# Kernel tuning notes

Measured on AMD Instinct MI355X. Metric: run time of the kernel, lower is better.

The kernel has to match this reference:

```python
import math
import jax
import jax.numpy as jnp
from jax import lax

D_MODEL = 2048
BATCH = 16
SEQ = 256
DEPTH = 2
DEC_BATCH = 2
DEC_SEQ = 1024
PAST_LEN = 256

GRID_W = 64
HEAD_DIM = 128
N_MIX_HEADS = D_MODEL // HEAD_DIM
HGRN_HEADS = N_MIX_HEADS // 4
HGRN_KDIM = 128
HGRN_VDIM = HEAD_DIM
GQA_Q_HEADS = (N_MIX_HEADS - HGRN_HEADS) // 2
GQA_KV_HEADS = GQA_Q_HEADS // 3
DIFF_HEADS = N_MIX_HEADS - HGRN_HEADS - GQA_Q_HEADS
DIFF_QK_DIM = HEAD_DIM // 2
DIFF_V_DIM = HEAD_DIM
HGRN_KW = HGRN_HEADS * HGRN_KDIM
HGRN_WIDTH = HGRN_HEADS * HGRN_VDIM
GQA_WIDTH = GQA_Q_HEADS * HEAD_DIM
DIFF_WIDTH = DIFF_HEADS * DIFF_V_DIM
MIX_WIDTH = HGRN_WIDTH + GQA_WIDTH + DIFF_WIDTH
SPLIT_SIZES = (HGRN_KW, HGRN_WIDTH, HGRN_WIDTH, HGRN_KW, HGRN_KW,
               GQA_Q_HEADS * HEAD_DIM, GQA_KV_HEADS * HEAD_DIM, GQA_KV_HEADS * HEAD_DIM,
               DIFF_HEADS * 2 * DIFF_QK_DIM, DIFF_HEADS * 2 * DIFF_QK_DIM, DIFF_HEADS * DIFF_V_DIM)
SPLIT_POINTS = tuple(sum(SPLIT_SIZES[:i + 1]) for i in range(len(SPLIT_SIZES) - 1))
IN_WIDTH = sum(SPLIT_SIZES)
FFN_DIM = ((8 * D_MODEL // 3 + 255) // 256) * 256
N_MOD = 9
Q_BLOCK = 128
HGRN_CHUNK = 64
ROPE_BASE = 10000.0
EPS = 1e-6


def rms_norm(x, g):
    xf = x.astype(jnp.float32)
    y = xf * lax.rsqrt(jnp.mean(xf * xf, axis=-1, keepdims=True) + EPS)
    return (y * g.astype(jnp.float32)).astype(x.dtype)


def axial_rope_tables(n_rows, dim):
    quarter = dim // 4
    rows = jnp.repeat(jnp.arange(n_rows), GRID_W)
    cols = jnp.tile(jnp.arange(GRID_W), n_rows)
    pos = jnp.stack([rows, cols], axis=-1).astype(jnp.float32)
    inv = ROPE_BASE ** (-jnp.arange(quarter, dtype=jnp.float32) / quarter)
    ang = pos[:, :, None] * inv
    return jnp.cos(ang), jnp.sin(ang)


def apply_axial_rope(x, cos, sin):
    dim = x.shape[-1]
    q = dim // 4
    xs = x.reshape(x.shape[:-1] + (2, 2, q))
    x1, x2 = xs[..., 0, :], xs[..., 1, :]
    bshape = (1, x.shape[1]) + (1,) * (x.ndim - 3) + (2, q)
    c = cos.reshape(bshape).astype(x.dtype)
    s = sin.reshape(bshape).astype(x.dtype)
    return jnp.stack([x1 * c - x2 * s, x2 * c + x1 * s], axis=-2).reshape(x.shape)


def sweep_query_blocks(block_fn, q):
    B, T = q.shape[0], q.shape[1]
    nb = T // Q_BLOCK
    qb = jnp.moveaxis(q.reshape((B, nb, Q_BLOCK) + q.shape[2:]), 1, 0)
    ob = lax.map(block_fn, qb)
    return jnp.moveaxis(ob, 0, 1).reshape((B, T) + ob.shape[3:])


def gqa_attend(q, k, v):
    B, _, Hq, Dh = q.shape
    Hkv = k.shape[2]
    G = Hq // Hkv
    scale = Dh ** -0.5

    def block(qb):
        qb = qb.reshape(B, Q_BLOCK, Hkv, G, Dh)
        s = jnp.einsum('bqhgd,bkhd->bhgqk', qb, k).astype(jnp.float32) * scale
        p = jax.nn.softmax(s, axis=-1).astype(v.dtype)
        return jnp.einsum('bhgqk,bkhd->bqhgd', p, v).reshape(B, Q_BLOCK, Hq * Dh)

    return sweep_query_blocks(block, q)


def diff_attend(q, k, v, lam, lam_init, sub_g):
    B, _, H, _, d = q.shape
    Dv = v.shape[-1]
    scale = d ** -0.5

    def block(qb):
        s = jnp.einsum('bqhcd,bkhcd->bhcqk', qb, k).astype(jnp.float32) * scale
        p = jax.nn.softmax(s, axis=-1)
        a = (p[:, :, 0] - lam * p[:, :, 1]).astype(v.dtype)
        o = jnp.einsum('bhqk,bkhe->bqhe', a, v)
        o = rms_norm(o, sub_g) * (1.0 - lam_init)
        return o.reshape(B, Q_BLOCK, H * Dv)

    return sweep_query_blocks(block, q)


def hgrn_lower_bounds(raw):
    p = jax.nn.softmax(raw.astype(jnp.float32), axis=0)
    cum = jnp.cumsum(p, axis=0)
    return cum - cum[0:1]


def hgrn_log_forget(z, lb):
    lbf = lb.astype(jnp.float32)
    return jnp.logaddexp(jnp.log(lbf), jnp.log1p(-lbf) + jax.nn.log_sigmoid(z.astype(jnp.float32)))


def hgrn_chunk_scan(q, k, v, logf, S0):
    B, T, H, _ = q.shape
    n = T // HGRN_CHUNK
    tri = jnp.tril(jnp.ones((HGRN_CHUNK, HGRN_CHUNK), dtype=bool))

    def to_chunks(a):
        return jnp.moveaxis(a.reshape(B, n, HGRN_CHUNK, H, a.shape[-1]), 1, 0)

    def step(S, inp):
        qc, kc, vc, lf = inp
        b = jnp.cumsum(lf, axis=1)
        b_last = b[:, -1]
        o_inter = jnp.einsum('bchk,bhkv->bchv', qc * jnp.exp(b), S)
        diff = b[:, :, None] - b[:, None, :]
        decay = jnp.exp(jnp.where(tri[None, :, :, None, None], diff, -jnp.inf))
        A = jnp.einsum('bthk,bshk,btshk->bhts', qc, kc, decay)
        o_intra = jnp.einsum('bhts,bshv->bthv', A, vc)
        S_new = jnp.exp(b_last)[..., None] * S + jnp.einsum(
            'bshk,bshv->bhkv', kc * jnp.exp(b_last[:, None] - b), vc)
        return S_new, o_inter + o_intra

    S_T, o = lax.scan(step, S0, (to_chunks(q), to_chunks(k), to_chunks(v), to_chunks(logf)))
    return jnp.moveaxis(o, 0, 1).reshape(B, T, H, v.shape[-1]), S_T


def hgrn_mixer(hq, hi, hg, hf_f, hf_b, lb, onorm_g, S0):
    B, T, _ = hq.shape
    f32 = jnp.float32
    q = jax.nn.silu(hq).reshape(B, T, HGRN_HEADS, HGRN_KDIM).astype(f32)
    v = hi.reshape(B, T, HGRN_HEADS, HGRN_VDIM).astype(f32)
    logf_f = hgrn_log_forget(hf_f, lb[0]).reshape(B, T, HGRN_HEADS, HGRN_KDIM)
    logf_b = hgrn_log_forget(hf_b, lb[1]).reshape(B, T, HGRN_HEADS, HGRN_KDIM)
    k_f = -jnp.expm1(logf_f)
    k_b = -jnp.expm1(logf_b)
    if S0 is None:
        S0_f = jnp.zeros((B, HGRN_HEADS, HGRN_KDIM, HGRN_VDIM), f32)
        S0_b = S0_f
    else:
        S0_f = S0[:, 0].astype(f32)
        S0_b = S0[:, 1].astype(f32)
    o_f, S_f = hgrn_chunk_scan(q, k_f, v, logf_f, S0_f)
    flip = lambda a: jnp.flip(a, axis=1)
    o_b, S_b = hgrn_chunk_scan(flip(q), flip(k_b), flip(v), flip(logf_b), S0_b)
    o = (o_f + flip(o_b)).astype(hq.dtype)
    o = rms_norm(o, onorm_g) * jax.nn.silu(hg).reshape(B, T, HGRN_HEADS, HGRN_VDIM)
    return o.reshape(B, T, HGRN_WIDTH), jnp.stack([S_f, S_b], axis=1).astype(hq.dtype)


def token_mixers(h, p, layer_idx, ctx, rope):
    B, T, _ = h.shape
    (hq, hi, hg, hff, hfb, gq, gk, gv, dq, dk, dv) = jnp.split(h @ p['w_in'], SPLIT_POINTS, axis=-1)
    o_h, S = hgrn_mixer(hq, hi, hg, hff, hfb, p['lb'], p['hgrn_onorm_g'],
                        None if ctx is None else ctx[4])
    q = rms_norm(gq.reshape(B, T, GQA_Q_HEADS, HEAD_DIM), p['gqa_qnorm_g'])
    k = rms_norm(gk.reshape(B, T, GQA_KV_HEADS, HEAD_DIM), p['gqa_knorm_g'])
    v = gv.reshape(B, T, GQA_KV_HEADS, HEAD_DIM)
    q2 = rms_norm(dq.reshape(B, T, DIFF_HEADS, 2, DIFF_QK_DIM), p['diff_qnorm_g'])
    k2 = rms_norm(dk.reshape(B, T, DIFF_HEADS, 2, DIFF_QK_DIM), p['diff_knorm_g'])
    v2 = dv.reshape(B, T, DIFF_HEADS, DIFF_V_DIM)
    lam_init = 0.8 - 0.6 * math.exp(-0.3 * layer_idx)
    lv = p['diff_lambda'].astype(jnp.float32)
    lam = jnp.exp(jnp.sum(lv[0] * lv[1])) - jnp.exp(jnp.sum(lv[2] * lv[3])) + lam_init
    if ctx is None:
        o_g = gqa_attend(q, k, v)
        o_d = diff_attend(q2, k2, v2, lam, lam_init, p['diff_subln_g'])
        new_ctx = (k, v, k2, v2, S)
    else:
        cos_g, sin_g, cos_d, sin_d = rope
        q = apply_axial_rope(q, cos_g, sin_g)
        k = apply_axial_rope(k, cos_g, sin_g)
        q2 = apply_axial_rope(q2, cos_d, sin_d)
        k2 = apply_axial_rope(k2, cos_d, sin_d)
        kc_g, vc_g, kc_d, vc_d = ctx[0], ctx[1], ctx[2], ctx[3]
        o_g = gqa_attend(q, jnp.concatenate([kc_g.astype(k.dtype), k], axis=1),
                         jnp.concatenate([vc_g.astype(v.dtype), v], axis=1))
        o_d = diff_attend(q2, jnp.concatenate([kc_d.astype(k2.dtype), k2], axis=1),
                          jnp.concatenate([vc_d.astype(v2.dtype), v2], axis=1),
                          lam, lam_init, p['diff_subln_g'])
        new_ctx = None
    out = jnp.concatenate([o_h, o_g, o_d], axis=-1) @ p['w_out']
    return out, new_ctx


def swiglu(h, wg, wu, wd):
    return (jax.nn.silu(h @ wg) * (h @ wu)) @ wd


def layer(x, cond, p, layer_idx, ctx, rope):
    mod = (jax.nn.silu(cond) @ p['w_mod'] + p['b_mod']).reshape(cond.shape[0], 1, N_MOD, D_MODEL)

    def mod_norm(x, j):
        shift, scale = mod[:, :, 3 * j], mod[:, :, 3 * j + 1]
        return rms_norm(x, p['norm_g'][j]) * (1.0 + scale) + shift

    x = x + mod[:, :, 2] * (0.5 * swiglu(mod_norm(x, 0), p['ffn_w_gate'][0], p['ffn_w_up'][0], p['ffn_w_down'][0]))
    m, new_ctx = token_mixers(mod_norm(x, 1), p, layer_idx, ctx, rope)
    x = x + mod[:, :, 5] * m
    x = x + mod[:, :, 8] * (0.5 * swiglu(mod_norm(x, 2), p['ffn_w_gate'][1], p['ffn_w_up'][1], p['ffn_w_down'][1]))
    return x, new_ctx


def setup_inputs(seed: int = 0) -> dict:
    key = jax.random.key(seed)
    ks = iter(jax.random.split(key, 32))
    f32 = jnp.float32
    nrm = lambda shape, s=1.0: jax.random.normal(next(ks), shape, f32) * s
    gain = lambda shape: 1.0 + 0.02 * jax.random.normal(next(ks), shape, f32)
    return {
        'x_prompt': nrm((BATCH, SEQ, D_MODEL)),
        'x_sample': nrm((DEC_BATCH, DEC_SEQ, D_MODEL)),
        'c': nrm((DEC_BATCH, D_MODEL)),
        'cache_gqa_k': nrm((DEC_BATCH, DEPTH, PAST_LEN, GQA_KV_HEADS, HEAD_DIM)),
        'cache_gqa_v': nrm((DEC_BATCH, DEPTH, PAST_LEN, GQA_KV_HEADS, HEAD_DIM)),
        'cache_diff_k': nrm((DEC_BATCH, DEPTH, PAST_LEN, DIFF_HEADS, 2, DIFF_QK_DIM)),
        'cache_diff_v': nrm((DEC_BATCH, DEPTH, PAST_LEN, DIFF_HEADS, DIFF_V_DIM)),
        'state_hgrn': nrm((DEC_BATCH, DEPTH, 2, HGRN_HEADS, HGRN_KDIM, HGRN_VDIM), 0.5),
        'c_ctx': nrm((D_MODEL,)),
        'w_mod': nrm((DEPTH, D_MODEL, N_MOD * D_MODEL), 0.5 * D_MODEL ** -0.5),
        'b_mod': nrm((DEPTH, N_MOD * D_MODEL), 0.02),
        'norm_g': gain((DEPTH, 3, D_MODEL)),
        'ffn_w_gate': nrm((DEPTH, 2, D_MODEL, FFN_DIM), D_MODEL ** -0.5),
        'ffn_w_up': nrm((DEPTH, 2, D_MODEL, FFN_DIM), D_MODEL ** -0.5),
        'ffn_w_down': nrm((DEPTH, 2, FFN_DIM, D_MODEL), FFN_DIM ** -0.5),
        'w_in': nrm((DEPTH, D_MODEL, IN_WIDTH), D_MODEL ** -0.5),
# ... rest of the reference not shown
```

## Files before the change

kernel.hip:

```cpp
#include <hip/hip_runtime.h>
#include <hip/hip_bf16.h>
#include <hip/hip_cooperative_groups.h>
#include <cstdio>
namespace cg = cooperative_groups;

#ifndef ONE_LAUNCH
#define ONE_LAUNCH 1
#endif

typedef __hip_bfloat16 bf16;
using bf16x8 = __attribute__((ext_vector_type(8))) short;
using f32x4 = __attribute__((ext_vector_type(4))) float;
#define DEVI __device__ __forceinline__

constexpr int D = 2048, MC = 4096, ML = 2048, M = 6144, FF = 5632, INW = 6144, NMODW = 18432;
constexpr int NT = 512;
constexpr int LDS_BYTES = 147456;
constexpr float EPS = 1e-6f;
constexpr size_t O_GK = 12582912, O_GV = 14680064, O_DK = 16777216, O_DV = 23068672, O_HS = 29360128;

constexpr size_t al(size_t x) { return (x + 255) & ~(size_t)255; }
constexpr size_t WS_CTL = 0;
constexpr size_t WS_BAR = 4096;
constexpr size_t WS_MOD = 4096 + 16384;
// ... 654 lines not shown
    m = mn;
    float ps = 0.f;
#pragma unroll
    for (int a = 0; a < 4; ++a)
#pragma unroll
      for (int j = 0; j < 4; ++j) { sc[a][j] = exp2f(sc[a][j] - mn); ps += sc[a][j]; }
    lsum = lsum * alpha + ps;
#pragma unroll
    for (int t = 0; t < 8; ++t)
#pragma unroll
      for (int j = 0; j < 4; ++j) o[t][j] *= alpha;
#pragma unroll
    for (int pp = 0; pp < 2; ++pp) {
      union { bf16x8 v; unsigned u[4]; } pb;
      pb.u[0] = pack2(sc[2 * pp][0], sc[2 * pp][1]); pb.u[1] = pack2(sc[2 * pp][2], sc[2 * pp][3]);
      pb.u[2] = pack2(sc[2 * pp + 1][0], sc[2 * pp + 1][1]); pb.u[3] = pack2(sc[2 * pp + 1][2], sc[2 * pp + 1][3]);
#pragma unroll
      for (int t = 0; t < 8; ++t) {
        bf16x8 vf = *(const bf16x8*)(vb + (t * 16 + fr) * 144 + pp * 64 + fq * 16);
        o[t] = __builtin_amdgcn_mfma_f32_16x16x32_bf16(vf, pb.v, o[t], 0, 0, 0);
      }
    }
    if (st + 1 < nst) {
      unsigned char* kw = g_lds + A_K0 + (cur ^ 1) * A_KB;
      unsigned char* vw = g_lds + A_V0 + (cur ^ 1) * A_VB;
#pragma unroll
      for (int i = 0; i < NKL; ++i) *(uint4*)(kw + klo[i]) = kr[i];
#pragma unroll
      for (int i = 0; i < 2; ++i) *(uint4*)(vw + vlo[i]) = vr[i];
    }
    __syncthreads();
  }
  lsum += __shfl_xor(lsum, 16);
  lsum += __shfl_xor(lsum, 32);
  float inv = 1.f / lsum;
#pragma unroll
  for (int t = 0; t < 8; ++t)
#pragma unroll
    for (int j = 0; j < 4; ++j) o[t][j] *= inv;
}

DEVI void attn_dual(const bf16* __restrict__ Qp, int qstride, const bf16* __restrict__ Kp, int kstride,
                    const bf16* __restrict__ Vt, int S, float scale_log2, f32x4 (&o0)[8], f32x4 (&o1)[8], int tid) {
  extern __shared__ __attribute__((aligned(16))) unsigned char g_lds[];
  const int lane = tid & 63, fr = lane & 15, fq = lane >> 4;
  bf16x8 qf[4];
#pragma unroll
  for (int ks = 0; ks < 4; ++ks) qf[ks] = *(const bf16x8*)(Qp + (size_t)fr * qstride + ks * 32 + fq * 8);
#pragma unroll
  for (int t = 0; t < 8; ++t) { o0[t] = f32x4{0.f, 0.f, 0.f, 0.f}; o1[t] = f32x4{0.f, 0.f, 0.f, 0.f}; }
  float m0 = -1e30f, l0 = 0.f, m1 = -1e30f, l1 = 0.f;
  int kgo[2], klo[2];
#pragma unroll
  for (int i = 0; i < 2; ++i) {
    int cidx = tid + i * NT, key = cidx >> 4, c8 = cidx & 15;
    int lrow = ((key >> 5) * 2 + ((key >> 2) & 1)) * 16 + ((key >> 3) & 3) * 4 + (key & 3);
    kgo[i] = key * kstride + c8 * 8;
    klo[i] = lrow * 272 + c8 * 16;
  }
  int vgo[2], vlo[2];
#pragma unroll
  for (int i = 0; i < 2; ++i) {
    int cidx = tid + i * NT, dv = cidx >> 3, c8 = cidx & 7;
    vgo[i] = dv * S + c8 * 8;
    vlo[i] = dv * 144 + c8 * 16;
  }
  uint4 kr0 = *(const uint4*)(Kp + kgo[0]), kr1 = *(const uint4*)(Kp + kgo[1]);
  uint4 vr0 = *(const uint4*)(Vt + vgo[0]), vr1 = *(const uint4*)(Vt + vgo[1]);
  *(uint4*)(g_lds + A_K0 + klo[0]) = kr0; *(uint4*)(g_lds + A_K0 + klo[1]) = kr1;
  *(uint4*)(g_lds + A_V0 + vlo[0]) = vr0; *(uint4*)(g_lds + A_V0 + vlo[1]) = vr1;
  __syncthreads();
  const int nst = S / 64;
  for (int st = 0; st < nst; ++st) {
    const int cur = st & 1;
    if (st + 1 < nst) {
      const bf16* kn = Kp + (size_t)(st + 1) * 64 * kstride;
      const bf16* vn = Vt + (st + 1) * 64;
      kr0 = *(const uint4*)(kn + kgo[0]); kr1 = *(const uint4*)(kn + kgo[1]);
      vr0 = *(const uint4*)(vn + vgo[0]); vr1 = *(const uint4*)(vn + vgo[1]);
    }
    const unsigned char* kb = g_lds + A_K0 + cur * A_KB;
    const unsigned char* vb = g_lds + A_V0 + cur * A_VB;
    f32x4 s0[4], s1[4];
#pragma unroll
    for (int a = 0; a < 4; ++a) {
      f32x4 a0 = f32x4{0.f, 0.f, 0.f, 0.f}, a1 = a0;
#pragma unroll
      for (int ks = 0; ks < 2; ++ks) {
        bf16x8 k0 = *(const bf16x8*)(kb + (a * 16 + fr) * 272 + ks * 64 + fq * 16);
        bf16x8 k1 = *(const bf16x8*)(kb + (a * 16 + fr) * 272 + (ks + 2) * 64 + fq * 16);
        a0 = __builtin_amdgcn_mfma_f32_16x16x32_bf16(k0, qf[ks], a0, 0, 0, 0);
        a1 = __builtin_amdgcn_mfma_f32_16x16x32_bf16(k1, qf[ks + 2], a1, 0, 0, 0);
      }
      s0[a] = a0; s1[a] = a1;
    }
    float x0 = -1e30f, x1 = -1e30f;
#pragma unroll
    for (int a = 0; a < 4; ++a)
#pragma unroll
      for (int j = 0; j < 4; ++j) {
        s0[a][j] *= scale_log2; x0 = fmaxf(x0, s0[a][j]);
        s1[a][j] *= scale_log2; x1 = fmaxf(x1, s1[a][j]);
      }
    x0 = fmaxf(x0, __shfl_xor(x0, 16)); x0 = fmaxf(x0, __shfl_xor(x0, 32));
    x1 = fmaxf(x1, __shfl_xor(x1, 16)); x1 = fmaxf(x1, __shfl_xor(x1, 32));
    const float n0 = fmaxf(m0, x0), n1 = fmaxf(m1, x1);
    const float al0 = exp2f(m0 - n0), al1 = exp2f(m1 - n1);
    m0 = n0; m1 = n1;
    float p0 = 0.f, p1 = 0.f;
#pragma unroll
    for (int a = 0; a < 4; ++a)
#pragma unroll
      for (int j = 0; j < 4; ++j) {
        s0[a][j] = exp2f(s0[a][j] - n0); p0 += s0[a][j];
        s1[a][j] = exp2f(s1[a][j] - n1); p1 += s1[a][j];
      }
    l0 = l0 * al0 + p0; l1 = l1 * al1 + p1;
#pragma unroll
    for (int t = 0; t < 8; ++t)
#pragma unroll
      for (int j = 0; j < 4; ++j) { o0[t][j] *= al0; o1[t][j] *= al1; }
#pragma unroll
    for (int pp = 0; pp < 2; ++pp) {
      typedef unsigned u32x4_t __attribute__((ext_vector_type(4)));
      const u32x4_t w0 = {pack2(s0[2 * pp][0], s0[2 * pp][1]), pack2(s0[2 * pp][2], s0[2 * pp][3]),
                          pack2(s0[2 * pp + 1][0], s0[2 * pp + 1][1]), pack2(s0[2 * pp + 1][2], s0[2 * pp + 1][3])};
      const u32x4_t w1 = {pack2(s1[2 * pp][0], s1[2 * pp][1]), pack2(s1[2 * pp][2], s1[2 * pp][3]),
                          pack2(s1[2 * pp + 1][0], s1[2 * pp + 1][1]), pack2(s1[2 * pp + 1][2], s1[2 * pp + 1][3])};
      struct { bf16x8 v; } b0 = {__builtin_bit_cast(bf16x8, w0)}, b1 = {__builtin_bit_cast(bf16x8, w1)};
#pragma unroll
      for (int t = 0; t < 8; ++t) {
        bf16x8 vf = *(const bf16x8*)(vb + (t * 16 + fr) * 144 + pp * 64 + fq * 16);
        o0[t] = __builtin_amdgcn_mfma_f32_16x16x32_bf16(vf, b0.v, o0[t], 0, 0, 0);
        o1[t] = __builtin_amdgcn_mfma_f32_16x16x32_bf16(vf, b1.v, o1[t], 0, 0, 0);
      }
    }
    if (st + 1 < nst) {
      unsigned char* kw = g_lds + A_K0 + (cur ^ 1) * A_KB;
      unsigned char* vw = g_lds + A_V0 + (cur ^ 1) * A_VB;
      *(uint4*)(kw + klo[0]) = kr0; *(uint4*)(kw + klo[1]) = kr1;
      *(uint4*)(vw + vlo[0]) = vr0; *(uint4*)(vw + vlo[1]) = vr1;
    }
    __syncthreads();
  }
  l0 += __shfl_xor(l0, 16); l0 += __shfl_xor(l0, 32);
  l1 += __shfl_xor(l1, 16); l1 += __shfl_xor(l1, 32);
  const float i0 = 1.f / l0, i1 = 1.f / l1;
#pragma unroll
  for (int t = 0; t < 8; ++t)
#pragma unroll
    for (int j = 0; j < 4; ++j) { o0[t][j] *= i0; o1[t][j] *= i1; }
}

DEVI void attn_item(int l, int ai) {
  P p; LOADP(ws); LOADP(dlam); LOADP(dsub);
  const int tid = otid(), lane = tid & 63, wave = tid >> 6, fr = lane & 15, fq = lane >> 4;
  bf16* MIX = (bf16*)(p.ws + WS_MIX);
  bool lat, diff; int b, h, qb;
  if (ai < 192) { lat = true; diff = ai < 96; int r = ai % 96; b = r / 48; h = (r % 48) / 8; qb = r % 8; }
  else { lat = false; int r = ai - 192; diff = r < 192; r = r % 192; b = r / 12; h = (r % 12) / 2; qb = r % 2; }
  const int S = lat ? 1280 : 256;
  const int rowbase = lat ? MC + b * 1024 : b * 256;
  const int q0 = qb * 128 + wave * 16;
  const size_t row = (size_t)rowbase + q0;
  const float LOG2E = 1.4426950408889634f;
  if (!diff) {
    const bf16* Q = (const bf16*)(p.ws + WS_QG) + row * 768 + h * 128;
    const int hk = h / 3;
    const bf16* K = lat ? (const bf16*)(p.ws + WS_KGL) + (size_t)b * 1280 * 256 + hk * 128
                        : (const bf16*)(p.ws + WS_KGC) + (size_t)b * 256 * 256 + hk * 128;
    const bf16* V = lat ? (const bf16*)(p.ws + WS_VGL) + (size_t)(b * 2 + hk) * 128 * 1280
                        : (const bf16*)(p.ws + WS_VGC) + (size_t)(b * 2 + hk) * 128 * 256;
    f32x4 o[8];
    attn_wave<128>(Q, 768, K, 256, V, S, 0.08838834764831845f * LOG2E, o, tid);
#pragma unroll
    for (int t = 0; t < 8; ++t) {
      uint2 w; w.x = pack2(o[t][0], o[t][1]); w.y = pack2(o[t][2], o[t][3]);
      *(uint2*)(MIX + (row + fr) * D + 512 + h * 128 + t * 16 + fq * 4) = w;
    }
  } else {
    const bf16* Q = (const bf16*)(p.ws + WS_QD) + row * 768 + h * 128;
    const bf16* K = lat ? (const bf16*)(p.ws + WS_KDL) + (size_t)b * 1280 * 768 + h * 128
                        : (const bf16*)(p.ws + WS_KDC) + (size_t)b * 256 * 768 + h * 128;
    const bf16* V = lat ? (const bf16*)(p.ws + WS_VDL) + (size_t)(b * 6 + h) * 128 * 1280
                        : (const bf16*)(p.ws + WS_VDC) + (size_t)(b * 6 + h) * 128 * 256;
    const float* lv = p.dlam + (size_t)l * 256;
    float d1 = wave_sum(lv[lane] * lv[64 + lane]);
    float d2 = wave_sum(lv[128 + lane] * lv[192 + lane]);
    float lam_init = 0.8f - 0.6f * expf(-0.3f * (float)l);
    float lam = expf(d1) - expf(d2) + lam_init;
    f32x4 o0[8], o1[8];
    attn_dual(Q, 768, K, 768, V, S, 0.125f * LOG2E, o0, o1, tid);
    float ss = 0.f;
#pragma unroll
    for (int t = 0; t < 8; ++t)
#pragma unroll
      for (int j = 0; j < 4; ++j) { o0[t][j] -= lam * o1[t][j]; ss += o0[t][j] * o0[t][j]; }
    ss += __shfl_xor(ss, 16);
    ss += __shfl_xor(ss, 32);
    float r = rsqrtf(ss * (1.f / 128.f) + EPS) * (1.f - lam_init);
    const float* sg = p.dsub + l * 128;
#pragma unroll
    for (int t = 0; t < 8; ++t) {
      float4 g4 = *(const float4*)(sg + t * 16 + fq * 4);
      uint2 w; w.x = pack2(o0[t][0] * r * g4.x, o0[t][1] * r * g4.y); w.y = pack2(o0[t][2] * r * g4.z, o0[t][3] * r * g4.w);
      *(uint2*)(MIX + (row + fr) * D + 1280 + h * 128 + t * 16 + fq * 4) = w;
    }
  }
}

constexpr int H_QD = 0;
constexpr int H_KD = H_QD + 64 * 136 * 2;
constexpr int H_KU = H_KD + 64 * 136 * 2;
constexpr int H_VT = H_KU + 128 * 72 * 2;
constexpr int H_ST = H_VT + 128 * 72 * 2;
constexpr int H_P = H_ST + 128 * 136 * 2;
constexpr int H_SEG = H_P + 64 * 72 * 2;
constexpr int H_BM = H_SEG + 4 * 128 * 4;
constexpr int H_END = H_BM + 4 * 128 * 4;
static_assert(H_END <= LDS_BYTES, "hgrn lds");

#define HGRN_FRONT(LOADQV) \
  float bb[16], kk[16]; \
  { const float* zp = PROJ + (size_t)(row0 + seg * 16) * INW + 1536 + dir * 512 + h * 128 + k; \
    const float* qp = PROJ + (size_t)(row0 + seg * 16) * INW + h * 128 + k; \
    const float* vp = qp + 512; \
    _Pragma("unroll") for (int i = 0; i < 16; ++i) { bb[i] = zp[(size_t)i * INW]; if (LOADQV) { qr[i] = qp[(size_t)i * INW]; vr[i] = vp[(size_t)i * INW]; } } \
    _Pragma("unroll") for (int i = 0; i < 16; ++i) { \
      float z = fminf(fmaxf(bb[i], -30.f), 30.f); \
      float ez = __expf(-z); \
      float sg = 1.f / (1.f + ez); \
      bb[i] = __logf(lbv + (1.f - lbv) * sg); \
      kk[i] = (1.f - lbv) * ez * sg; } } \
  if (!dir) { _Pragma("unroll") for (int i = 1; i < 16; ++i) bb[i] += bb[i - 1]; } \
  else { _Pragma("unroll") for (int i = 14; i >= 0; --i) bb[i] += bb[i + 1]; } \
  segtot[seg * 128 + k] = dir ? bb[0] : bb[15]; \
  __syncthreads(); \
  { float off = 0.f; \
    _Pragma("unroll") for (int s2 = 0; s2 < 4; ++s2) { float tv = segtot[s2 * 128 + k]; if (dir ? (s2 > seg) : (s2 < seg)) off += tv; } \
    _Pragma("unroll") for (int i = 0; i < 16; ++i) bb[i] += off; } \
  if (seg == 2) bmid_s[k] = bb[0]; \
  if (!dir && seg == 3) blast_s[k] = bb[15]; \
  if (dir && seg == 0) blast_s[k] = bb[0]; \
  __syncthreads();

#define HGRN_DECODE() \
  const bool lat = id < 256; \
  const int id2 = lat ? id : id - 256; \
  const int cc = lat ? 15 - (id2 >> 4) : 3 - (id2 >> 7); \
  const int scan = lat ? (id2 & 15) : (id2 & 127); \
  const int b = scan >> 3, h = (scan >> 1) & 3, dir = scan & 1; \
  const int nch = lat ? 16 : 4, rowbase = lat ? MC + b * 1024 : b * 256; \
  const int c = dir ? nch - 1 - cc : cc; \
  const int row0 = rowbase + c * 64; \
  const int slot0 = lat ? scan * 16 : 256 + scan * 4; \
  const int k = tid & 127, seg = tid >> 7; \
  const float lbv = ((const float*)(p.ws + WS_LB))[(l * 2 + dir) * 512 + h * 128 + k];

DEVI void hgrn_p1(int l, int id) {
  extern __shared__ __attribute__((aligned(16))) unsigned char g_lds[];
  P p; LOADP(ws);
  const int tid = otid(), lane = tid & 63, wave = tid >> 6, fr = lane & 15, fq = lane >> 4;
  unsigned short* KUs = (unsigned short*)(g_lds + H_KU);
  unsigned short* VTs = (unsigned short*)(g_lds + H_VT);
  float* segtot = (float*)(g_lds + H_SEG);
  float* bmid_s = (float*)(g_lds + H_BM);
  float* blast_s = bmid_s + 128;
  const float* PROJ = (const float*)(p.ws + WS_PROJ);
  HGRN_DECODE();
  float qr[16], vr[16];
  HGRN_FRONT(true);
  {
    const float bl = blast_s[k];
    unsigned ku[8], vv[8];
#pragma unroll
    for (int i = 0; i < 16; i += 2) {
      ku[i >> 1] = pack2(kk[i] * __expf(bl - bb[i]), kk[i + 1] * __expf(bl - bb[i + 1]));
      vv[i >> 1] = pack2(vr[i], vr[i + 1]);
    }
    uint4* kd = (uint4*)(KUs + k * 72 + seg * 16);
    kd[0] = uint4{ku[0], ku[1], ku[2], ku[3]}; kd[1] = uint4{ku[4], ku[5], ku[6], ku[7]};
    uint4* vd = (uint4*)(VTs + k * 72 + seg * 16);
    vd[0] = uint4{vv[0], vv[1], vv[2], vv[3]}; vd[1] = uint4{vv[4], vv[5], vv[6], vv[7]};
    if (seg == 0) ((float*)(p.ws + WS_HD))[(size_t)(slot0 + cc) * 128 + k] = __expf(bl);
  }
  __syncthreads();
  {
    f32x4 U[8];
#pragma unroll
    for (int vt = 0; vt < 8; ++vt) U[vt] = f32x4{0.f, 0.f, 0.f, 0.f};
#pragma unroll
    for (int ks = 0; ks < 2; ++ks) {
      bf16x8 af = *(const bf16x8*)(KUs + (wave * 16 + fr) * 72 + ks * 32 + fq * 8);
#pragma unroll
      for (int vt = 0; vt < 8; ++vt) {
        bf16x8 bf = *(const bf16x8*)(VTs + (vt * 16 + fr) * 72 + ks * 32 + fq * 8);
        U[vt] = __builtin_amdgcn_mfma_f32_16x16x32_bf16(af, bf, U[vt], 0, 0, 0);
      }
    }
    f32x4* hu = (f32x4*)(p.ws + WS_HU) + (size_t)(slot0 + cc) * 4096 + wave * 512 + lane;
#pragma unroll
    for (int vt = 0; vt < 8; ++vt) hu[vt * 64] = U[vt];
  }
  __syncthreads();
}

DEVI void hgrn_p3(int l, int id) {
  extern __shared__ __attribute__((aligned(16))) unsigned char g_lds[];
  P p; LOADP(ws); LOADP(out); LOADP(shg); LOADP(onorm_g);
  const int tid = otid(), lane = tid & 63, wave = tid >> 6, fr = lane & 15, fq = lane >> 4;
  unsigned short* QDs = (unsigned short*)(g_lds + H_QD);
  unsigned short* KDs = (unsigned short*)(g_lds + H_KD);
  unsigned short* QEs = (unsigned short*)(g_lds + H_KU);
  unsigned short* VTs = (unsigned short*)(g_lds + H_VT);
  unsigned short* STs = (unsigned short*)(g_lds + H_ST);
  unsigned short* Ps = (unsigned short*)(g_lds + H_P);
  float* segtot = (float*)(g_lds + H_SEG);
  float* bmid_s = (float*)(g_lds + H_BM);
  float* blast_s = bmid_s + 128;
  const float* PROJ = (const float*)(p.ws + WS_PROJ);
  const bool lat = id < 128;
  const int id2 = lat ? id : id - 128;
  const int nch = lat ? 16 : 4;
  const int c = lat ? (id2 & 15) : (id2 & 3);
  const int bh = lat ? (id2 >> 4) : (id2 >> 2);
  const int b = bh >> 2, h = bh & 3;
  const int row0 = (lat ? MC + b * 1024 : b * 256) + c * 64;
  const int k = tid & 127, seg = tid >> 7;
  const int tt = wave >> 1, vt0 = (wave & 1) * 4;
  f32x4 o[4];
#pragma unroll
  for (int n = 0; n < 4; ++n) o[n] = f32x4{0.f, 0.f, 0.f, 0.f};
  float qr[16], vr[16];
#pragma unroll
  for (int dir = 0; dir < 2; ++dir) {
    const int cc = dir ? nch - 1 - c : c;
    const int scan = bh * 2 + dir;
    const int slot0 = lat ? scan * 16 : 256 + scan * 4;
    const float lbv = ((const float*)(p.ws + WS_LB))[(l * 2 + dir) * 512 + h * 128 + k];
    f32x4 S[8];
    if (lat) {
      const float* st = p.shg + ((((size_t)b * 2 + l) * 2 + dir) * 4 + h) * 16384;
#pragma unroll
      for (int vt = 0; vt < 8; ++vt)
#pragma unroll
        for (int j = 0; j < 4; ++j) S[vt][j] = st[(wave * 16 + fq * 4 + j) * 128 + vt * 16 + fr];
    } else {
#pragma unroll
      for (int vt = 0; vt < 8; ++vt) S[vt] = f32x4{0.f, 0.f, 0.f, 0.f};
    }
#pragma unroll 2
    for (int j2 = 0; j2 < cc; ++j2) {
      const f32x4* hu = (const f32x4*)(p.ws + WS_HU) + (size_t)(slot0 + j2) * 4096 + wave * 512 + lane;
      const f32x4 dd = *(const f32x4*)((const float*)(p.ws + WS_HD) + (size_t)(slot0 + j2) * 128 + wave * 16 + fq * 4);
#pragma unroll
      for (int vt = 0; vt < 8; ++vt) { f32x4 u = hu[vt * 64]; S[vt] = S[vt] * dd + u; }
    }
#pragma unroll
    for (int vt = 0; vt < 8; ++vt) {
      uint2 w; w.x = pack2(S[vt][0], S[vt][1]); w.y = pack2(S[vt][2], S[vt][3]);
      *(uint2*)(STs + (vt * 16 + fr) * 136 + wave * 16 + fq * 4) = w;
    }
    if (!lat && cc == nch - 1) {
      const f32x4* hu = (const f32x4*)(p.ws + WS_HU) + (size_t)(slot0 + cc) * 4096 + wave * 512 + lane;
      const f32x4 dd = *(const f32x4*)((const float*)(p.ws + WS_HD) + (size_t)(slot0 + cc) * 128 + wave * 16 + fq * 4);
      float* so = p.out + O_HS + ((((size_t)b * 2 + l) * 2 + dir) * 4 + h) * 16384;
#pragma unroll
      for (int vt = 0; vt < 8; ++vt) {
        f32x4 u = hu[vt * 64];
        f32x4 sf = S[vt] * dd + u;
#pragma unroll
        for (int j = 0; j < 4; ++j) so[(wave * 16 + fq * 4 + j) * 128 + vt * 16 + fr] = sf[j];
      }
    }
    HGRN_FRONT(dir == 0);
    {
      const float bm = bmid_s[k];
      unsigned vv[8];
#pragma unroll
      for (int i = 0; i < 16; i += 2) {
        int t = seg * 16 + i;
        const float q0 = silu(qr[i]), q1 = silu(qr[i + 1]);
        QDs[t * 136 + k] = f2bf(q0 * __expf(bb[i] - bm));
        QDs[(t + 1) * 136 + k] = f2bf(q1 * __expf(bb[i + 1] - bm));
        QEs[t * 136 + k] = f2bf(q0 * __expf(bb[i]));
        QEs[(t + 1) * 136 + k] = f2bf(q1 * __expf(bb[i + 1]));
        KDs[t * 136 + k] = f2bf(kk[i] * __expf(bm - bb[i]));
        KDs[(t + 1) * 136 + k] = f2bf(kk[i + 1] * __expf(bm - bb[i + 1]));
        vv[i >> 1] = pack2(vr[i], vr[i + 1]);
      }
      if (dir == 0) {
        uint4* vd = (uint4*)(VTs + k * 72 + seg * 16);
        vd[0] = uint4{vv[0], vv[1], vv[2], vv[3]}; vd[1] = uint4{vv[4], vv[5], vv[6], vv[7]};
      }
    }
    __syncthreads();
    {
      const int st0 = (wave & 1) * 2;
      f32x4 a0 = f32x4{0.f, 0.f, 0.f, 0.f}, a1 = a0;
#pragma unroll
      for (int ks = 0; ks < 4; ++ks) {
        bf16x8 af = *(const bf16x8*)(QDs + (tt * 16 + fr) * 136 + ks * 32 + fq * 8);
        bf16x8 b0 = *(const bf16x8*)(KDs + (st0 * 16 + fr) * 136 + ks * 32 + fq * 8);
        bf16x8 b1 = *(const bf16x8*)(KDs + ((st0 + 1) * 16 + fr) * 136 + ks * 32 + fq * 8);
        a0 = __builtin_amdgcn_mfma_f32_16x16x32_bf16(af, b0, a0, 0, 0, 0);
        a1 = __builtin_amdgcn_mfma_f32_16x16x32_bf16(af, b1, a1, 0, 0, 0);
      }
#pragma unroll
      for (int j = 0; j < 4; ++j) {
        int t = tt * 16 + fq * 4 + j, s2 = st0 * 16 + fr;
        bool k0 = dir ? (s2 >= t) : (s2 <= t), k1 = dir ? (s2 + 16 >= t) : (s2 + 16 <= t);
        Ps[t * 72 + s2] = f2bf(k0 ? a0[j] : 0.f);
        Ps[t * 72 + s2 + 16] = f2bf(k1 ? a1[j] : 0.f);
      }
    }
    __syncthreads();
#pragma unroll
    for (int ks = 0; ks < 4; ++ks) {
      bf16x8 af = *(const bf16x8*)(QEs + (tt * 16 + fr) * 136 + ks * 32 + fq * 8);
#pragma unroll
      for (int n = 0; n < 4; ++n) {
        bf16x8 bf = *(const bf16x8*)(STs + ((vt0 + n) * 16 + fr) * 136 + ks * 32 + fq * 8);
        o[n] = __builtin_amdgcn_mfma_f32_16x16x32_bf16(af, bf, o[n], 0, 0, 0);
      }
    }
#pragma unroll
    for (int ks = 0; ks < 2; ++ks) {
      bf16x8 af = *(const bf16x8*)(Ps + (tt * 16 + fr) * 72 + ks * 32 + fq * 8);
#pragma unroll
      for (int n = 0; n < 4; ++n) {
        bf16x8 bf = *(const bf16x8*)(VTs + ((vt0 + n) * 16 + fr) * 72 + ks * 32 + fq * 8);
        o[n] = __builtin_amdgcn_mfma_f32_16x16x32_bf16(af, bf, o[n], 0, 0, 0);
      }
    }
    __syncthreads();
  }
  {
    float hgv[4][4];
    const float* hg = PROJ + (size_t)(row0 + tt * 16 + fq * 4) * INW + 1024 + h * 128 + vt0 * 16 + fr;
#pragma unroll
    for (int j = 0; j < 4; ++j)
#pragma unroll
      for (int n = 0; n < 4; ++n) hgv[j][n] = hg[(size_t)j * INW + n * 16];
    float ss[4];
#pragma unroll
    for (int j = 0; j < 4; ++j) {
      float a = 0.f;
#pragma unroll
      for (int n = 0; n < 4; ++n) a += o[n][j] * o[n][j];
      a += __shfl_xor(a, 1); a += __shfl_xor(a, 2); a += __shfl_xor(a, 4); a += __shfl_xor(a, 8);
      ss[j] = a;
    }
    float* red = segtot;
    if (fr == 0) {
#pragma unroll
      for (int j = 0; j < 4; ++j) red[(tt * 16 + fq * 4 + j) * 2 + (wave & 1)] = ss[j];
    }
    __syncthreads();
    unsigned short* MIX = (unsigned short*)(p.ws + WS_MIX);
    const float* g = p.onorm_g + l * 128 + vt0 * 16 + fr;
#pragma unroll
    for (int j = 0; j < 4; ++j) {
      const int t = tt * 16 + fq * 4 + j;
      const float r = rsqrtf((red[t * 2] + red[t * 2 + 1]) * (1.f / 128.f) + EPS);
#pragma unroll
      for (int n = 0; n < 4; ++n)
        MIX[(size_t)(row0 + t) * D + h * 128 + (vt0 + n) * 16 + fr] = f2bf(o[n][j] * r * g[n * 16] * silu(hgv[j][n]));
    }
  }
  __syncthreads();
}

DEVI void mix_phase(int l, int which) {
  __shared__ int s_item;
  int* ctr;
  { P p; LOADP(ws); ctr = (int*)(p.ws + WS_CTL) + l * 2 + which; }
  const int nitems = which == 0 ? 1184 : 960;
  while (true) {
    if (otid() == 0) s_item = atomicAdd(ctr, 1);
    __syncthreads();
    const int item = s_item;
    __syncthreads();
    if (item >= nitems) break;
    if (which == 0) {
      if (item < 416) prep_item(l, item);
      else hgrn_p1(l, item - 416);
    } else {
      if (item < 128) hgrn_p3(l, item);
      else if (item < 320) attn_item(l, item - 128);
      else if (item < 576) hgrn_p3(l, 128 + item - 320);
      else attn_item(l, 192 + item - 576);
    }
  }
}

DEVI void comb_phase(int l) {
  P p; LOADP(ws); LOADP(onorm_g);
  const int tid = otid(), lane = tid & 63, wave = tid >> 6;
  const float* PROJ = (const float*)(p.ws + WS_PROJ);
  const float* OH = (const float*)(p.ws + WS_OH);
  unsigned short* MIX = (unsigned short*)(p.ws + WS_MIX);
  const float* g = p.onorm_g + l * 128;
  for (int u = obid() * 8 + wave; u < M * 4; u += ogdim() * 8) {
    int row = u >> 2, h = u & 3;
    const float* a = OH + (size_t)row * 512 + h * 128;
    const float* b2 = a + (size_t)M * 512;
    float x0 = a[lane] + b2[lane], x1 = a[64 + lane] + b2[64 + lane];
    float ss = wave_sum(x0 * x0 + x1 * x1);
    float r = rsqrtf(ss * (1.f / 128.f) + EPS);
    const float* hg = PROJ + (size_t)row * INW + 1024 + h * 128;
    MIX[(size_t)row * D + h * 128 + lane] = f2bf(x0 * r * g[lane] * silu(hg[lane]));
    MIX[(size_t)row * D + h * 128 + 64 + lane] = f2bf(x1 * r * g[64 + lane] * silu(hg[64 + lane]));
  }
}

constexpr int NPHASE = 23;
#define RUN(idx, ...) do { if (ph_lo <= (idx) && (idx) < ph_hi) { if ((idx) > ph_lo && (idx) > 1) xcd_barrier(); __VA_ARGS__; } } while (0)
constexpr int GMF = 4;
template <int L>
DEVI void layer_program(cg::grid_group& grid, const int ph_lo, const int ph_hi) {
  constexpr int B0 = 1 + L * 11;
  RUN(B0 + 0, norm_phase(L, 0, L == 0));
  RUN(B0 + 1, { P p; LOADP(ws);
    gemm_phase<1, GMF, false, 1>((const bf16*)(p.ws + WS_H), (const bf16*)(p.ws + WS_WT) + (size_t)L * WL_ELEMS + WL_GU, M, 2 * FF, D, nullptr, (bf16*)(p.ws + WS_ACT), nullptr, 0.f);
    side_work(1 + L * 6 + 0, L * SIDE_PER_LAYER + SR_G2); });
  RUN(B0 + 2, { P p; LOADP(ws); LOADP(out); LOADP(x_prompt); LOADP(x_sample);
    unsigned* lflags = (unsigned*)(p.ws + WS_CTL) + 64 + (L * 2 + 0) * 8;
    gemm_phase<1, GMF, false, 3>((const bf16*)(p.ws + WS_H), (const bf16*)(p.ws + WS_WT) + (size_t)L * WL_ELEMS + WL_GU, M, 2 * FF, D, nullptr, (bf16*)(p.ws + WS_ACT), nullptr, 0.f,
                  nullptr, nullptr, lflags);
    gemm_phase<2, GMF, L == 0, 2>((const bf16*)(p.ws + WS_ACT), (const bf16*)(p.ws + WS_WT) + (size_t)L * WL_ELEMS + WL_D, M, D, FF, p.out, nullptr,
                  (const float*)(p.ws + WS_MOD) + (size_t)L * 3 * NMODW + 2 * D, 0.5f, p.x_prompt, p.x_sample, lflags);
    side_work(1 + L * 6 + 1, L * SIDE_PER_LAYER + SR_G4); });
  RUN(B0 + 3, norm_phase(L, 1));
  RUN(B0 + 4, { P p; LOADP(ws);
    gemm_phase<0, GMF>((const bf16*)(p.ws + WS_H), (const bf16*)(p.ws + WS_WT) + (size_t)L * WL_ELEMS + WL_IN, M, INW, D, (float*)(p.ws + WS_PROJ), nullptr, nullptr, 0.f);
    side_work(1 + L * 6 + 2, L * SIDE_PER_LAYER + SR_G5); });
  RUN(B0 + 5, mix_phase(L, 0));
  RUN(B0 + 6, mix_phase(L, 1));
  RUN(B0 + 7, { P p; LOADP(ws); LOADP(out);
    gemm_phase<2, GMF>((const bf16*)(p.ws + WS_MIX), (const bf16*)(p.ws + WS_WT) + (size_t)L * WL_ELEMS + WL_OUT, M, D, D, p.out, nullptr,
                  (const float*)(p.ws + WS_MOD) + (size_t)L * 3 * NMODW + 5 * D, 1.f);
    side_work(1 + L * 6 + 3, L * SIDE_PER_LAYER + SR_G6); });
  RUN(B0 + 8, norm_phase(L, 2));
  RUN(B0 + 9, { P p; LOADP(ws);
    gemm_phase<1, GMF, false, 1>((const bf16*)(p.ws + WS_H), (const bf16*)(p.ws + WS_WT) + (size_t)L * WL_ELEMS + WL_GU + (size_t)11264 * 2048, M, 2 * FF, D, nullptr, (bf16*)(p.ws + WS_ACT), nullptr, 0.f);
    side_work(1 + L * 6 + 4, L * SIDE_PER_LAYER + SR_G6); });
  RUN(B0 + 10, { P p; LOADP(ws); LOADP(out);
    unsigned* lflags = (unsigned*)(p.ws + WS_CTL) + 64 + (L * 2 + 1) * 8;
    gemm_phase<1, GMF, false, 3>((const bf16*)(p.ws + WS_H), (const bf16*)(p.ws + WS_WT) + (size_t)L * WL_ELEMS + WL_GU + (size_t)11264 * 2048, M, 2 * FF, D, nullptr, (bf16*)(p.ws + WS_ACT), nullptr, 0.f,
                  nullptr, nullptr, lflags);
    gemm_phase<2, GMF, false, 2>((const bf16*)(p.ws + WS_ACT), (const bf16*)(p.ws + WS_WT) + (size_t)L * WL_ELEMS + WL_D + (size_t)2048 * 5632, M, D, FF, p.out, nullptr,
                  (const float*)(p.ws + WS_MOD) + (size_t)L * 3 * NMODW + 8 * D, 0.5f, nullptr, nullptr, lflags);
    side_work(1 + L * 6 + 5, (L == 0 ? SIDE_PER_LAYER + SR_G2 : SIDE_TOTAL)); });
}

__global__ void __launch_bounds__(NT) fwd_kernel(P parg) {
  extern __shared__ __attribute__((aligned(16))) unsigned char g_lds[];
  cg::grid_group grid = cg::this_grid();
  const int ph_lo = karg_int((int)__builtin_offsetof(P, ph_lo)), ph_hi = karg_int((int)__builtin_offsetof(P, ph_hi));
  if (otid() < 4) ((volatile LAS unsigned*)(g_lds + XB_ST_OFF))[otid()] = 0u;
  __syncthreads();
  RUN(0, phase0());
  if (ph_lo == 0 && ph_hi > 1) {
    grid.sync();
    xcd_barrier_post();
  }
  layer_program<0>(grid, ph_lo, ph_hi);
  layer_program<1>(grid, ph_lo, ph_hi);
}

extern "C" void kernel_launch(void* const* d_in, const int* in_sizes, int n_in, void* d_out, int out_size,
                              void* d_ws, size_t ws_size, hipStream_t stream) {
  static int grid_blocks = 0;
  if (!grid_blocks) {
    if (ws_size < WS_END) { fprintf(stderr, "kernel_launch: workspace too small: %zu < %zu\n", ws_size, (size_t)WS_END); grid_blocks = -1; return; }
    int dev = 0, cus = 0, per_cu = 0;
    hipGetDevice(&dev);
    hipDeviceGetAttribute(&cus, hipDeviceAttributeMultiprocessorCount, dev);
    if (hipFuncSetAttribute((const void*)fwd_kernel, hipFuncAttributeMaxDynamicSharedMemorySize, LDS_BYTES) != hipSuccess)
      fprintf(stderr, "kernel_launch: hipFuncSetAttribute failed\n");
    hipOccupancyMaxActiveBlocksPerMultiprocessor(&per_cu, (const void*)fwd_kernel, NT, LDS_BYTES);
    if (per_cu < 1) { fprintf(stderr, "kernel_launch: occupancy query says %d blocks/CU\n", per_cu); per_cu = 1; }
    (void)hipGetLastError();
    grid_blocks = cus * per_cu;
  }
  if (grid_blocks < 0) return;
  (void)hipMemsetAsync(d_ws, 0, WS_MOD, stream);
  P p{};
  const float** pp = (const float**)&p;
  for (int i = 0; i < 25; ++i) pp[i] = (const float*)d_in[i];
  p.out = (float*)d_out; p.ws = (unsigned char*)d_ws;
#if ONE_LAUNCH
  p.ph_lo = 0; p.ph_hi = NPHASE;
  void* args[] = {&p};
  hipError_t e = hipLaunchCooperativeKernel((const void*)fwd_kernel, dim3(grid_blocks), dim3(NT), args, LDS_BYTES, stream);
  if (e != hipSuccess) fprintf(stderr, "cooperative launch failed: %s (grid %d)\n", hipGetErrorString(e), grid_blocks);
#else
  for (int ph = 0; ph < NPHASE; ++ph) {
    p.ph_lo = ph; p.ph_hi = ph + 1;
    hipLaunchKernelGGL(fwd_kernel, dim3(grid_blocks), dim3(NT), LDS_BYTES, stream, p);
  }
#endif
}
```

Before: 2.911 ms.

## Process two query tiles per wave in GQA attention and reorder mix-phase items

Adds an attn_pair routine in which each wave handles 32 query rows as two 16-row tiles that share every K/V tile loaded into LDS. The GQA items therefore cover 256 query rows per block instead of 128, halving the GQA item count and the K/V staging traffic per query. The dynamic work queue is also reordered so latent attention items come first, then all HGRN p3 items, then context attention. The cost is higher register pressure from two sets of accumulators and fewer, larger items, which can worsen load balance.

```diff
diff --git a/kernel.hip b/kernel.hip
--- a/kernel.hip
+++ b/kernel.hip
@@ -830,16 +830,132 @@
     for (int j = 0; j < 4; ++j) { o0[t][j] *= i0; o1[t][j] *= i1; }
 }
 
+DEVI void attn_pair(const bf16* __restrict__ Qp, int qstride, const bf16* __restrict__ Kp, int kstride,
+                    const bf16* __restrict__ Vt, int S, float scale_log2, f32x4 (&o0)[8], f32x4 (&o1)[8], int tid) {
+  extern __shared__ __attribute__((aligned(16))) unsigned char g_lds[];
+  const int lane = tid & 63, fr = lane & 15, fq = lane >> 4;
+  bf16x8 qa[4], qb[4];
+#pragma unroll
+  for (int ks = 0; ks < 4; ++ks) {
+    qa[ks] = *(const bf16x8*)(Qp + (size_t)fr * qstride + ks * 32 + fq * 8);
+    qb[ks] = *(const bf16x8*)(Qp + (size_t)(16 + fr) * qstride + ks * 32 + fq * 8);
+  }
+#pragma unroll
+  for (int t = 0; t < 8; ++t) { o0[t] = f32x4{0.f, 0.f, 0.f, 0.f}; o1[t] = f32x4{0.f, 0.f, 0.f, 0.f}; }
+  float m0 = -1e30f, l0 = 0.f, m1 = -1e30f, l1 = 0.f;
+  int kgo[2], klo[2];
+#pragma unroll
+  for (int i = 0; i < 2; ++i) {
+    int cidx = tid + i * NT, key = cidx >> 4, c8 = cidx & 15;
+    int lrow = ((key >> 5) * 2 + ((key >> 2) & 1)) * 16 + ((key >> 3) & 3) * 4 + (key & 3);
+    kgo[i] = key * kstride + c8 * 8;
+    klo[i] = lrow * 272 + c8 * 16;
+  }
+  int vgo[2], vlo[2];
+#pragma unroll
+  for (int i = 0; i < 2; ++i) {
+    int cidx = tid + i * NT, dv = cidx >> 3, c8 = cidx & 7;
+    vgo[i] = dv * S + c8 * 8;
+    vlo[i] = dv * 144 + c8 * 16;
+  }
+  uint4 kr0 = *(const uint4*)(Kp + kgo[0]), kr1 = *(const uint4*)(Kp + kgo[1]);
+  uint4 vr0 = *(const uint4*)(Vt + vgo[0]), vr1 = *(const uint4*)(Vt + vgo[1]);
+  *(uint4*)(g_lds + A_K0 + klo[0]) = kr0; *(uint4*)(g_lds + A_K0 + klo[1]) = kr1;
+  *(uint4*)(g_lds + A_V0 + vlo[0]) = vr0; *(uint4*)(g_lds + A_V0 + vlo[1]) = vr1;
+  __syncthreads();
+  const int nst = S / 64;
+  for (int st = 0; st < nst; ++st) {
+    const int cur = st & 1;
+    if (st + 1 < nst) {
+      const bf16* kn = Kp + (size_t)(st + 1) * 64 * kstride;
+      const bf16* vn = Vt + (st + 1) * 64;
+      kr0 = *(const uint4*)(kn + kgo[0]); kr1 = *(const uint4*)(kn + kgo[1]);
+      vr0 = *(const uint4*)(vn + vgo[0]); vr1 = *(const uint4*)(vn + vgo[1]);
+    }
+    const unsigned char* kb = g_lds + A_K0 + cur * A_KB;
+    const unsigned char* vb = g_lds + A_V0 + cur * A_VB;
+    f32x4 s0[4], s1[4];
+#pragma unroll
+    for (int a = 0; a < 4; ++a) {
+      f32x4 a0 = f32x4{0.f, 0.f, 0.f, 0.f}, a1 = a0;
+#pragma unroll
+      for (int ks = 0; ks < 4; ++ks) {
+        bf16x8 k0 = *(const bf16x8*)(kb + (a * 16 + fr) * 272 + ks * 64 + fq * 16);
+        a0 = __builtin_amdgcn_mfma_f32_16x16x32_bf16(k0, qa[ks], a0, 0, 0, 0);
+        a1 = __builtin_amdgcn_mfma_f32_16x16x32_bf16(k0, qb[ks], a1, 0, 0, 0);
+      }
+      s0[a] = a0; s1[a] = a1;
+    }
+    float x0 = -1e30f, x1 = -1e30f;
+#pragma unroll
+    for (int a = 0; a < 4; ++a)
+#pragma unroll
+      for (int j = 0; j < 4; ++j) {
+        s0[a][j] *= scale_log2; x0 = fmaxf(x0, s0[a][j]);
+        s1[a][j] *= scale_log2; x1 = fmaxf(x1, s1[a][j]);
+      }
+    x0 = fmaxf(x0, __shfl_xor(x0, 16)); x0 = fmaxf(x0, __shfl_xor(x0, 32));
+    x1 = fmaxf(x1, __shfl_xor(x1, 16)); x1 = fmaxf(x1, __shfl_xor(x1, 32));
+    const float n0 = fmaxf(m0, x0), n1 = fmaxf(m1, x1);
+    const float al0 = exp2f(m0 - n0), al1 = exp2f(m1 - n1);
+    m0 = n0; m1 = n1;
+    float p0 = 0.f, p1 = 0.f;
+#pragma unroll
+    for (int a = 0; a < 4; ++a)
+#pragma unroll
+      for (int j = 0; j < 4; ++j) {
+        s0[a][j] = exp2f(s0[a][j] - n0); p0 += s0[a][j];
+        s1[a][j] = exp2f(s1[a][j] - n1); p1 += s1[a][j];
+      }
+    l0 = l0 * al0 + p0; l1 = l1 * al1 + p1;
+#pragma unroll
+    for (int t = 0; t < 8; ++t)
+#pragma unroll
+      for (int j = 0; j < 4; ++j) { o0[t][j] *= al0; o1[t][j] *= al1; }
+#pragma unroll
+    for (int pp = 0; pp < 2; ++pp) {
+      typedef unsigned u32x4_t __attribute__((ext_vector_type(4)));
+      const u32x4_t w0 = {pack2(s0[2 * pp][0], s0[2 * pp][1]), pack2(s0[2 * pp][2], s0[2 * pp][3]),
+                          pack2(s0[2 * pp + 1][0], s0[2 * pp + 1][1]), pack2(s0[2 * pp + 1][2], s0[2 * pp + 1][3])};
+      const u32x4_t w1 = {pack2(s1[2 * pp][0], s1[2 * pp][1]), pack2(s1[2 * pp][2], s1[2 * pp][3]),
+                          pack2(s1[2 * pp + 1][0], s1[2 * pp + 1][1]), pack2(s1[2 * pp + 1][2], s1[2 * pp + 1][3])};
+      struct { bf16x8 v; } b0 = {__builtin_bit_cast(bf16x8, w0)}, b1 = {__builtin_bit_cast(bf16x8, w1)};
+#pragma unroll
+      for (int t = 0; t < 8; ++t) {
+        bf16x8 vf = *(const bf16x8*)(vb + (t * 16 + fr) * 144 + pp * 64 + fq * 16);
+        o0[t] = __builtin_amdgcn_mfma_f32_16x16x32_bf16(vf, b0.v, o0[t], 0, 0, 0);
+        o1[t] = __builtin_amdgcn_mfma_f32_16x16x32_bf16(vf, b1.v, o1[t], 0, 0, 0);
+      }
+    }
+    if (st + 1 < nst) {
+      unsigned char* kw = g_lds + A_K0 + (cur ^ 1) * A_KB;
+      unsigned char* vw = g_lds + A_V0 + (cur ^ 1) * A_VB;
+      *(uint4*)(kw + klo[0]) = kr0; *(uint4*)(kw + klo[1]) = kr1;
+      *(uint4*)(vw + vlo[0]) = vr0; *(uint4*)(vw + vlo[1]) = vr1;
+    }
+    __syncthreads();
+  }
+  l0 += __shfl_xor(l0, 16); l0 += __shfl_xor(l0, 32);
+  l1 += __shfl_xor(l1, 16); l1 += __shfl_xor(l1, 32);
+  const float i0 = 1.f / l0, i1 = 1.f / l1;
+#pragma unroll
+  for (int t = 0; t < 8; ++t)
+#pragma unroll
+    for (int j = 0; j < 4; ++j) { o0[t][j] *= i0; o1[t][j] *= i1; }
+}
+
 DEVI void attn_item(int l, int ai) {
   P p; LOADP(ws); LOADP(dlam); LOADP(dsub);
   const int tid = otid(), lane = tid & 63, wave = tid >> 6, fr = lane & 15, fq = lane >> 4;
   bf16* MIX = (bf16*)(p.ws + WS_MIX);
   bool lat, diff; int b, h, qb;
-  if (ai < 192) { lat = true; diff = ai < 96; int r = ai % 96; b = r / 48; h = (r % 48) / 8; qb = r % 8; }
-  else { lat = false; int r = ai - 192; diff = r < 192; r = r % 192; b = r / 12; h = (r % 12) / 2; qb = r % 2; }
+  if (ai < 96) { lat = true; diff = true; b = ai / 48; h = (ai % 48) / 8; qb = ai % 8; }
+  else if (ai < 144) { lat = true; diff = false; int r = ai - 96; b = r / 24; h = (r % 24) / 4; qb = r % 4; }
+  else if (ai < 336) { lat = false; diff = true; int r = ai - 144; b = r / 12; h = (r % 12) / 2; qb = r % 2; }
+  else { lat = false; diff = false; int r = ai - 336; b = r / 6; h = r % 6; qb = 0; }
   const int S = lat ? 1280 : 256;
   const int rowbase = lat ? MC + b * 1024 : b * 256;
-  const int q0 = qb * 128 + wave * 16;
+  const int q0 = diff ? qb * 128 + wave * 16 : qb * 256 + wave * 32;
   const size_t row = (size_t)rowbase + q0;
   const float LOG2E = 1.4426950408889634f;
   if (!diff) {
@@ -849,12 +965,14 @@
                         : (const bf16*)(p.ws + WS_KGC) + (size_t)b * 256 * 256 + hk * 128;
     const bf16* V = lat ? (const bf16*)(p.ws + WS_VGL) + (size_t)(b * 2 + hk) * 128 * 1280
                         : (const bf16*)(p.ws + WS_VGC) + (size_t)(b * 2 + hk) * 128 * 256;
-    f32x4 o[8];
-    attn_wave<128>(Q, 768, K, 256, V, S, 0.08838834764831845f * LOG2E, o, tid);
+    f32x4 oa[8], ob[8];
+    attn_pair(Q, 768, K, 256, V, S, 0.08838834764831845f * LOG2E, oa, ob, tid);
 #pragma unroll
     for (int t = 0; t < 8; ++t) {
-      uint2 w; w.x = pack2(o[t][0], o[t][1]); w.y = pack2(o[t][2], o[t][3]);
+      uint2 w; w.x = pack2(oa[t][0], oa[t][1]); w.y = pack2(oa[t][2], oa[t][3]);
       *(uint2*)(MIX + (row + fr) * D + 512 + h * 128 + t * 16 + fq * 4) = w;
+      uint2 w2; w2.x = pack2(ob[t][0], ob[t][1]); w2.y = pack2(ob[t][2], ob[t][3]);
+      *(uint2*)(MIX + (row + 16 + fr) * D + 512 + h * 128 + t * 16 + fq * 4) = w2;
     }
   } else {
     const bf16* Q = (const bf16*)(p.ws + WS_QD) + row * 768 + h * 128;
@@ -1153,7 +1271,7 @@
   __shared__ int s_item;
   int* ctr;
   { P p; LOADP(ws); ctr = (int*)(p.ws + WS_CTL) + l * 2 + which; }
-  const int nitems = which == 0 ? 1184 : 960;
+  const int nitems = which == 0 ? 1184 : 816;
   while (true) {
     if (otid() == 0) s_item = atomicAdd(ctr, 1);
     __syncthreads();
@@ -1164,10 +1282,9 @@
       if (item < 416) prep_item(l, item);
       else hgrn_p1(l, item - 416);
     } else {
-      if (item < 128) hgrn_p3(l, item);
-      else if (item < 320) attn_item(l, item - 128);
-      else if (item < 576) hgrn_p3(l, 128 + item - 320);
-      else attn_item(l, 192 + item - 576);
+      if (item < 144) attn_item(l, item);
+      else if (item < 528) hgrn_p3(l, item - 144);
+      else attn_item(l, 144 + item - 528);
     }
   }
 }
```

Measured after the change: 2.858 ms. About the same (-1.8%).
